# Performance work log

Measured on AMD Instinct MI355X. Metric: run time of the kernel, lower is better.

Reference implementation:

```python
"""Hybrid decoder residual block (Griffin-style gated parallel mixers).

Inputs:  x (BATCH, SEQ, D_MODEL) float32 plus per-layer parameters (leading DEPTH axis).
Output:  (BATCH, SEQ, D_MODEL) float32.

Per layer:
  h  = RMSNorm(x)
  p  = h @ w_in  -> columns split into [SWA q | SWA k | SWA v | MLA q-latent | MLA kv-latent | MLA rope-key | gate_swa | gate_mla]
  A  = sliding-window GQA (window 128) with learned per-head sinks, rotary on full head dim, banded 128-blocks
  B  = multi-head latent attention (low-rank q / kv, decoupled rotary key), causal, swept in 128-query blocks
  y  = sigmoid(gate_swa) * (A @ w_o_swa) + sigmoid(gate_mla) * (B @ w_o_mla)
  x  = x + y @ w_out
  x  = x + SwiGLU(RMSNorm(x))
final RMSNorm.
"""
import jax, jax.numpy as jnp
from jax import lax
import numpy as np

D_MODEL = 1024
BATCH = 8
SEQ = 4096
DEPTH = 1

EPS = 1e-6
ROPE_THETA = 10000.0
BLOCK = 128

HEAD_DIM = 64
SWA_HEADS = 8
SWA_KV_HEADS = 2
SWA_GROUP = SWA_HEADS // SWA_KV_HEADS
WINDOW = 128

MLA_HEADS = 8
MLA_NOPE_DIM = 64
MLA_ROPE_DIM = 32
MLA_V_DIM = 64
MLA_QK_DIM = MLA_NOPE_DIM + MLA_ROPE_DIM
Q_LORA_RANK = 384
KV_LORA_RANK = 256

D_FF = -(-8 * D_MODEL // (3 * 256)) * 256

IN_SIZES = [
    SWA_HEADS * HEAD_DIM,
    SWA_KV_HEADS * HEAD_DIM,
    SWA_KV_HEADS * HEAD_DIM,
    Q_LORA_RANK,
    KV_LORA_RANK,
    MLA_ROPE_DIM,
    D_MODEL,
    D_MODEL,
]
IN_WIDTH = int(sum(IN_SIZES))
IN_OFFSETS = [int(v) for v in np.cumsum(IN_SIZES)[:-1]]


def rmsnorm(x, g):
    xf = x.astype(jnp.float32)
    xf = xf * lax.rsqrt(jnp.mean(xf * xf, axis=-1, keepdims=True) + EPS)
    return (xf * g.astype(jnp.float32)).astype(x.dtype)


def rope_tables(seq, dim):
    inv = ROPE_THETA ** (-jnp.arange(0, dim, 2, dtype=jnp.float32) / dim)
    ang = jnp.arange(seq, dtype=jnp.float32)[:, None] * inv[None, :]
    return jnp.cos(ang)[:, None, :], jnp.sin(ang)[:, None, :]


def apply_rope(x, cos, sin):
    xf = x.astype(jnp.float32)
    x1, x2 = jnp.split(xf, 2, axis=-1)
    out = jnp.concatenate([x1 * cos - x2 * sin, x2 * cos + x1 * sin], axis=-1)
    return out.astype(x.dtype)


def swa_sink_attention(q, k, v, sinks):
    B, S = q.shape[0], q.shape[1]
    nb = S // BLOCK
    qb = q.reshape(B, nb, BLOCK, SWA_KV_HEADS, SWA_GROUP, HEAD_DIM)

    def band(t):
        tp = jnp.pad(t, ((0, 0), (BLOCK, 0), (0, 0), (0, 0)))
        tb = tp.reshape(B, nb + 1, BLOCK, SWA_KV_HEADS, HEAD_DIM)
        return jnp.concatenate([tb[:, :-1], tb[:, 1:]], axis=2)

    kw, vw = band(k), band(v)
    s = jnp.einsum('bnqhgd,bnkhd->bnhgqk', qb, kw,
                   preferred_element_type=jnp.float32) * (HEAD_DIM ** -0.5)
    qi = jnp.arange(BLOCK)[:, None]
    kj = jnp.arange(2 * BLOCK)[None, :]
    diff = qi - kj + BLOCK
    band_ok = (diff >= 0) & (diff < WINDOW)
    kpos = jnp.arange(nb)[:, None] * BLOCK + kj - BLOCK
    mask = band_ok[None] & (kpos >= 0)[:, None, :]
    s = jnp.where(mask[None, :, None, None], s, -jnp.inf)
    sink = sinks.astype(jnp.float32).reshape(1, 1, SWA_KV_HEADS, SWA_GROUP, 1, 1)
    m = jnp.maximum(jnp.max(s, axis=-1, keepdims=True), sink)
    p = jnp.exp(s - m)
    denom = jnp.sum(p, axis=-1, keepdims=True) + jnp.exp(sink - m)
    p = (p / denom).astype(v.dtype)
    o = jnp.einsum('bnhgqk,bnkhd->bnqhgd', p, vw)
    return o.reshape(B, S, SWA_HEADS * HEAD_DIM)


def mla_attention(q_nope, q_rope, k_nope, k_rope, v):
    B, S = q_nope.shape[0], q_nope.shape[1]
    nb = S // BLOCK
    scale = MLA_QK_DIM ** -0.5
    kpos = jnp.arange(S)

    def to_blocks(t):
        return jnp.moveaxis(t.reshape(B, nb, BLOCK, *t.shape[2:]), 1, 0)

    def one_block(args):
        qn, qr, n = args
        s = (jnp.einsum('bqhd,bkhd->bhqk', qn, k_nope, preferred_element_type=jnp.float32)
             + jnp.einsum('bqhr,bkr->bhqk', qr, k_rope, preferred_element_type=jnp.float32)) * scale
        qpos = n * BLOCK + jnp.arange(BLOCK)
        causal = kpos[None, :] <= qpos[:, None]
        s = jnp.where(causal[None, None], s, -jnp.inf)
        p = jax.nn.softmax(s, axis=-1).astype(v.dtype)
        return jnp.einsum('bhqk,bkhd->bqhd', p, v)

    o = lax.map(one_block, (to_blocks(q_nope), to_blocks(q_rope), jnp.arange(nb)))
    return jnp.moveaxis(o, 0, 1).reshape(B, S, MLA_HEADS * MLA_V_DIM)


def setup_inputs(seed: int = 0) -> dict:
    key = jax.random.key(seed)
    ks = jax.random.split(key, 17)
    f32 = jnp.float32

    def w(k, shape, fan_in):
        return jax.random.normal(k, shape, f32) * (fan_in ** -0.5)

    def gain(k, shape):
        return 1.0 + 0.02 * jax.random.normal(k, shape, f32)

    L = DEPTH
    return {
        "x": jax.random.normal(ks[0], (BATCH, SEQ, D_MODEL), f32),
        "mix_norm_g": gain(ks[1], (L, D_MODEL)),
        "w_in": w(ks[2], (L, D_MODEL, IN_WIDTH), D_MODEL),
        "swa_sinks": 0.5 * jax.random.normal(ks[3], (L, SWA_HEADS), f32),
        "q_norm_g": gain(ks[4], (L, Q_LORA_RANK)),
        "w_uq": w(ks[5], (L, Q_LORA_RANK, MLA_HEADS * MLA_QK_DIM), Q_LORA_RANK),
        "kv_norm_g": gain(ks[6], (L, KV_LORA_RANK)),
        "w_ukv": w(ks[7], (L, KV_LORA_RANK, MLA_HEADS * (MLA_NOPE_DIM + MLA_V_DIM)), KV_LORA_RANK),
        "w_o_swa": w(ks[8], (L, SWA_HEADS * HEAD_DIM, D_MODEL), SWA_HEADS * HEAD_DIM),
        "w_o_mla": w(ks[9], (L, MLA_HEADS * MLA_V_DIM, D_MODEL), MLA_HEADS * MLA_V_DIM),
        "w_out": w(ks[10], (L, D_MODEL, D_MODEL), D_MODEL),
        "ffn_norm_g": gain(ks[11], (L, D_MODEL)),
        "w_gate": w(ks[12], (L, D_MODEL, D_FF), D_MODEL),
        "w_up": w(ks[13], (L, D_MODEL, D_FF), D_MODEL),
        "w_down": w(ks[14], (L, D_FF, D_MODEL), D_FF),
        "final_norm_g": gain(ks[15], (D_MODEL,)),
    }


def reference(x, mix_norm_g, w_in, swa_sinks, q_norm_g, w_uq, kv_norm_g, w_ukv,
              w_o_swa, w_o_mla, w_out, ffn_norm_g, w_gate, w_up, w_down, final_norm_g):
    B, S = x.shape[0], x.shape[1]
    cos_a, sin_a = rope_tables(S, HEAD_DIM)
    cos_b, sin_b = rope_tables(S, MLA_ROPE_DIM)

    for l in range(DEPTH):
        h = rmsnorm(x, mix_norm_g[l])
        proj = h @ w_in[l]
        qa, ka, va, q_lat, kv_lat, k_r, g_a, g_b = jnp.split(proj, IN_OFFSETS, axis=-1)

        qa = apply_rope(qa.reshape(B, S, SWA_HEADS, HEAD_DIM), cos_a, sin_a)
        ka = apply_rope(ka.reshape(B, S, SWA_KV_HEADS, HEAD_DIM), cos_a, sin_a)
        va = va.reshape(B, S, SWA_KV_HEADS, HEAD_DIM)
        o_a = swa_sink_attention(qa, ka, va, swa_sinks[l])

        cq = rmsnorm(q_lat, q_norm_g[l])
        qb = (cq @ w_uq[l]).reshape(B, S, MLA_HEADS, MLA_QK_DIM)
        q_nope, q_rope = jnp.split(qb, [MLA_NOPE_DIM], axis=-1)
        q_rope = apply_rope(q_rope, cos_b, sin_b)
        ckv = rmsnorm(kv_lat, kv_norm_g[l])
        kvb = (ckv @ w_ukv[l]).reshape(B, S, MLA_HEADS, MLA_NOPE_DIM + MLA_V_DIM)
        k_nope, vb = jnp.split(kvb, [MLA_NOPE_DIM], axis=-1)
        k_rope = apply_rope(k_r[:, :, None, :], cos_b, sin_b)[:, :, 0, :]
        o_b = mla_attention(q_nope, q_rope, k_nope, k_rope, vb)

        y = jax.nn.sigmoid(g_a) * (o_a @ w_o_swa[l]) + jax.nn.sigmoid(g_b) * (o_b @ w_o_mla[l])
        x = x + y @ w_out[l]

        h = rmsnorm(x, ffn_norm_g[l])
        x = x + (jax.nn.silu(h @ w_gate[l]) * (h @ w_up[l])) @ w_down[l]

    return rmsnorm(x, final_norm_g)
```

## Files before the change

### kernel.hip

```cpp
#include <hip/hip_runtime.h>
#include <hip/hip_cooperative_groups.h>
#include <cstdio>
#include <cstdint>
namespace cg = cooperative_groups;

#ifndef MK_N_LAUNCHES
#define MK_N_LAUNCHES 1
#endif

#define LAS __attribute__((address_space(3)))
#define GAS __attribute__((address_space(1)))
typedef unsigned short bf16_t;
typedef short bf16x8 __attribute__((ext_vector_type(8)));
typedef short s16x4 __attribute__((ext_vector_type(4)));
typedef float f32x2 __attribute__((ext_vector_type(2)));
typedef float f32x4 __attribute__((ext_vector_type(4)));
typedef float f32x16 __attribute__((ext_vector_type(16)));
typedef unsigned u32x2 __attribute__((ext_vector_type(2)));
typedef unsigned u32x4 __attribute__((ext_vector_type(4)));
typedef __bf16 bf16x2_t __attribute__((ext_vector_type(2)));

constexpr int NB = 8, SEQ = 4096, T = NB * SEQ, DM = 1024, DFF = 2816;
constexpr int INW = 3488, NV1 = 3584;
constexpr int O_QA = 0, O_KA = 512, O_VA = 640, O_QL = 768, O_KVL = 1152, O_KR = 1408, O_GA = 1440, O_GB = 2464;
constexpr float EPS = 1e-6f;
constexpr float LOG2E = 1.4426950408889634f;
constexpr float QA_SCALE = 0.125f * LOG2E;
constexpr float QM_SCALE = 0.10206207261596577f * LOG2E;

constexpr size_t MiB = 1u << 20;
constexpr size_t WS_W1T = 0 * MiB, WS_WUQT = 7 * MiB, WS_WUKVT = 8 * MiB, WS_WOT = 9 * MiB, WS_WOUTT = 11 * MiB, WS_WGUT = 13 * MiB, WS_WDT = 24 * MiB;
constexpr size_t WS_TAB = 30 * MiB;
constexpr size_t WS_SSQ = 32 * MiB;
constexpr size_t WS_XN = 38 * MiB;
constexpr size_t WS_SG = 102 * MiB;
constexpr size_t WS_QA = 230 * MiB;
constexpr size_t WS_KA = 262 * MiB, WS_VA = 270 * MiB;
constexpr size_t WS_QLAT = 278 * MiB, WS_KVLAT = 302 * MiB;
constexpr size_t WS_QM = 318 * MiB, WS_KM = 366 * MiB;
constexpr size_t WS_VM = 414 * MiB, WS_OB = 446 * MiB;
constexpr size_t WS_CTL = 478 * MiB, CTL_BYTES = 16384;
constexpr size_t WS_END = 479 * MiB;
constexpr size_t WS_Y = WS_QM;
constexpr size_t WS_HDN = WS_SG;
static_assert(WS_HDN + (size_t)T * DFF * 2 <= WS_QLAT && WS_Y + (size_t)T * DM * 2 <= WS_VM, "overlays");

constexpr int NWAVES = 8;
constexpr int RING_BYTES = 131072, MISC_OFF = RING_BYTES + 320, LDS_BYTES = 147456;

__device__ __forceinline__ unsigned cvtpk(float lo, float hi) { f32x2 v = {lo, hi}; bf16x2_t b = __builtin_convertvector(v, bf16x2_t); return __builtin_bit_cast(unsigned, b); }
__device__ __forceinline__ u32x4 pack8(f32x4 a, f32x4 b) { u32x4 w; w.x = cvtpk(a[0], a[1]); w.y = cvtpk(a[2], a[3]); w.z = cvtpk(b[0], b[1]); w.w = cvtpk(b[2], b[3]); return w; }
__device__ __forceinline__ u32x2 pack4(f32x4 a) { u32x2 w; w.x = cvtpk(a[0], a[1]); w.y = cvtpk(a[2], a[3]); return w; }
__device__ __forceinline__ float bf_lo(unsigned w) { return __uint_as_float(w << 16); }
__device__ __forceinline__ float bf_hi(unsigned w) { return __uint_as_float(w & 0xffff0000u); }
__device__ __forceinline__ float sigmoidf_fast(float x) { return __builtin_amdgcn_rcpf(1.0f + __builtin_amdgcn_exp2f(-x * LOG2E)); }
__device__ __forceinline__ float wave_sum(float v) {
#pragma unroll
    for (int o = 1; o < 64; o <<= 1) v += __shfl_xor(v, o);
    return v;
}
__device__ __forceinline__ float sumsq4(f32x4 a) { return (a[0] * a[0] + a[1] * a[1]) + (a[2] * a[2] + a[3] * a[3]); }

namespace pg8 {
constexpr int BM = 256, BK = 64, HALF = 128, HTB = HALF * BK * 2, STAGE_BYTES = 8 * HTB, NXCD = 8, WGM = 8;
__host__ __device__ __forceinline__ int lds_byte(int r, int c) { const int st = (r >> 4) * 2 + (c >> 5), rr = r & 15, cc = c & 31, ob = rr * 64 + cc * 2; return st * 1024 + (ob ^ (((ob >> 9) & 1) << 5)); }
__host__ __device__ __forceinline__ void stage_rc(int b, int& R, int& C) { const int st = b / 1024, sb = b % 1024, swz = sb ^ (((sb >> 9) & 1) << 5); R = (st >> 1) * 16 + swz / 64; C = (st & 1) * 32 + (swz % 64) / 2; }
// ... 321 lines not shown
    const float* SSQ; bf16_t* HDN;
    __device__ __forceinline__ void operator()(f32x4 (&acc)[2][2][4][2], const Unit& u, int wr, int wc, int fr, int fq) const {
        const int rbase = u.pm * 256 + wr * 64 + fr, cb = u.pn * 128 + 32 * wc + 8 * fq;
#pragma unroll
        for (int ai = 0; ai < 2; ++ai)
#pragma unroll
            for (int m = 0; m < 4; ++m) {
                const int r = rbase + ai * 128 + m * 16;
                float ss = 0.f;
#pragma unroll
                for (int i = 0; i < 4; ++i) { const f32x4 s4 = *(const f32x4*)(SSQ + (size_t)r * 16 + 4 * i); ss += (s4[0] + s4[1]) + (s4[2] + s4[3]); }
                const float rs = __builtin_amdgcn_rsqf(ss * (1.0f / 1024.0f) + EPS);
                f32x4 h0, h1;
#pragma unroll
                for (int e = 0; e < 4; ++e) {
                    const float g0 = acc[ai][0][m][0][e] * rs, g1 = acc[ai][0][m][1][e] * rs;
                    h0[e] = g0 * sigmoidf_fast(g0) * (acc[ai][1][m][0][e] * rs); h1[e] = g1 * sigmoidf_fast(g1) * (acc[ai][1][m][1][e] * rs);
                }
                *(u32x4*)(HDN + (size_t)r * DFF + cb) = pack8(h0, h1);
            }
    }
};
struct EpiRes2 {
    float* OUT; float* SSQ;
    __device__ __forceinline__ void operator()(f32x4 (&acc)[2][2][4][2], const Unit& u, int wr, int wc, int fr, int fq) const {
        const int rbase = u.pm * 256 + wr * 64 + fr, cb = u.pn * 256 + 32 * wc + 8 * fq;
#pragma unroll
        for (int ai = 0; ai < 2; ++ai)
#pragma unroll
            for (int m = 0; m < 4; ++m) {
                const int r = rbase + ai * 128 + m * 16; float q = 0.f;
#pragma unroll
                for (int bj = 0; bj < 2; ++bj) {
                    const size_t o = (size_t)r * 1024 + cb + 128 * bj;
                    const f32x4 v0 = *(const f32x4*)(OUT + o) + acc[ai][bj][m][0], v1 = *(const f32x4*)(OUT + o + 4) + acc[ai][bj][m][1];
                    *(f32x4*)(OUT + o) = v0; *(f32x4*)(OUT + o + 4) = v1;
                    q += sumsq4(v0) + sumsq4(v1);
                }
                q += __shfl_xor(q, 16); q += __shfl_xor(q, 32);
                if (fq == 0) SSQ[(size_t)r * 16 + 4 * u.pn + wc] = q;
            }
    }
};

namespace att {
constexpr int KSLOT = 12288, VSLOT = 8192;
constexpr int LDS_K = 0, LDS_V = 2 * KSLOT, LDS_WS = LDS_V + 2 * VSLOT, LDS_OST = LDS_WS + NWAVES * 256, LDS_TOTAL = LDS_OST + NWAVES * 4096;
static_assert(LDS_TOTAL <= RING_BYTES, "attention LDS");
__device__ __forceinline__ int crow(int r, int hi) { return (r & 3) + 8 * (r >> 2) + 4 * hi; }
__device__ __forceinline__ void glds16(const void* g, unsigned lds_base) {
    unsigned sv; asm volatile("s_mov_b32 %0, m0\n\ts_mov_b32 m0, %2\n\ts_nop 0\n\tglobal_load_lds_dwordx4 %1, off\n\ts_mov_b32 m0, %0" : "=&s"(sv) : "v"(g), "s"(lds_base) : "memory"); }
#define ATT_WAIT_BAR() asm volatile("s_waitcnt vmcnt(0) lgkmcnt(0)\n\ts_barrier" ::: "memory")
#define MX3(a, b, c) __builtin_fmaxf(__builtin_fmaxf((a), (b)), (c))
__device__ __forceinline__ float rowmax(const f32x16& p0, const f32x16& p1) {
    float a = MX3(p0[0], p0[1], p1[0]), b = MX3(p0[2], p0[3], p1[1]); a = MX3(a, p1[2], p1[3]);
#pragma unroll
    for (int r = 4; r < 16; r += 4) { a = MX3(a, p0[r], p0[r + 1]); b = MX3(b, p0[r + 2], p0[r + 3]); a = MX3(a, p1[r], p1[r + 1]); b = MX3(b, p1[r + 2], p1[r + 3]); }
    float m = __builtin_fmaxf(a, b); auto rr = __builtin_amdgcn_permlane32_swap(__float_as_uint(m), __float_as_uint(m), false, false);
    return __builtin_fmaxf(__uint_as_float(rr[0]), __uint_as_float(rr[1])); }
typedef short v4i16_t __attribute__((ext_vector_type(4)));
__device__ __forceinline__ s16x4 vtr(const LAS char* p) { return __builtin_bit_cast(s16x4, __builtin_amdgcn_ds_read_tr16_b64_v4i16((LAS v4i16_t*)p)); }

template <int DQK, bool SWA>
__device__ __forceinline__ void unit(const bf16_t* Qw, int qpitch, const bf16_t* Kb, int kpitch, const bf16_t* Vb, int vpitch, bf16_t* Ow, int opitch,
                                     int pos0, int t0, int t1, int band_from, float m_init, float l_init, LAS unsigned char* lds) {
    constexpr int NKS = DQK / 16, NCH = DQK / 8;
    const int tid = threadIdx.x, lane = tid & 63, r32 = lane & 31, hi = lane >> 5; const int wid = __builtin_amdgcn_readfirstlane(tid >> 6);
    const unsigned lds0 = (unsigned)(uintptr_t)lds;
    LAS float* wsf = (LAS float*)(lds + LDS_WS) + wid * 64;
    const bf16_t* ksrc = Kb + (size_t)lane * kpitch + wid * 8;
    const bf16_t* vsrc = Vb + (size_t)(16 * (wid & 3) + (lane >> 2)) * vpitch + (wid >> 2) * 32 + (lane & 3) * 8;
    const unsigned kdst = lds0 + LDS_K + wid * 1024, vdst = lds0 + LDS_V + wid * 1024;
#define ATT_DMA(t, s) do { glds16(ksrc + (size_t)(t) * 64 * kpitch, (unsigned)__builtin_amdgcn_readfirstlane(kdst + (s) * KSLOT)); \
        if (NCH > 8 && wid + 8 < NCH) glds16(ksrc + (size_t)(t) * 64 * kpitch + 64, (unsigned)__builtin_amdgcn_readfirstlane(kdst + (s) * KSLOT + 8192)); \
        glds16(vsrc + (size_t)(t) * 64 * vpitch, (unsigned)__builtin_amdgcn_readfirstlane(vdst + (s) * VSLOT)); } while (0)
    ATT_DMA(t0, 0);
    bf16x8 qr[NKS];
#pragma unroll
    for (int d0 = 0; d0 < NKS; ++d0) qr[d0] = *(const bf16x8*)(Qw + (size_t)r32 * qpitch + d0 * 16 + hi * 8);
    float mrun = m_init, l_reg = (hi == 0) ? l_init : 0.f; f32x16 o[2]; o[0] = f32x16{}; o[1] = f32x16{};
    const int qpos = pos0 + r32;
    int slot = 0;
    for (int t = t0; t < t1; ++t) {
        ATT_WAIT_BAR();
        if (t + 1 < t1) ATT_DMA(t + 1, slot ^ 1);
        const LAS unsigned char* kb = lds + LDS_K + slot * KSLOT + hi * 1024 + r32 * 16;
        f32x16 p0 = f32x16{}, p1 = f32x16{};
#pragma unroll
        for (int d0 = 0; d0 < NKS; ++d0) {
            const bf16x8 b0 = *(const LAS bf16x8*)(kb + d0 * 2048), b1 = *(const LAS bf16x8*)(kb + d0 * 2048 + 512);
            p0 = __builtin_amdgcn_mfma_f32_32x32x16_bf16(b0, qr[d0], p0, 0, 0, 0);
            p1 = __builtin_amdgcn_mfma_f32_32x32x16_bf16(b1, qr[d0], p1, 0, 0, 0);
        }
        if (SWA || t >= band_from) {
            const int kb0 = t * 64 + 4 * hi;
#pragma unroll
            for (int r = 0; r < 16; ++r) {
                const int kv = kb0 + (r & 3) + 8 * (r >> 2);
                bool ok0 = kv <= qpos, ok1 = kv + 32 <= qpos;
                if (SWA) { ok0 = ok0 && (kv > qpos - 128); ok1 = ok1 && (kv + 32 > qpos - 128); }
                if (!ok0) p0[r] = -__builtin_inff(); if (!ok1) p1[r] = -__builtin_inff();
            }
        }
        const float rm = rowmax(p0, p1);
        const float mnew = __builtin_fmaxf(mrun, rm);
        if (__any(mnew > mrun)) {
            const float f = __builtin_amdgcn_exp2f(mrun - mnew);
            l_reg *= f; mrun = mnew;
            if (hi == 0) wsf[r32] = f;
#pragma unroll
            for (int r = 0; r < 16; ++r) { const float fr_ = wsf[crow(r, hi)]; o[0][r] *= fr_; o[1][r] *= fr_; }
        }
        float sacc = 0.f;
#pragma unroll
        for (int r = 0; r < 16; ++r) { p0[r] = __builtin_amdgcn_exp2f(p0[r] - mrun); p1[r] = __builtin_amdgcn_exp2f(p1[r] - mrun); sacc += p0[r] + p1[r]; }
        l_reg += sacc;
        u32x4 pw[4];
        pw[0] = (u32x4){cvtpk(p0[0], p0[1]), cvtpk(p0[2], p0[3]), cvtpk(p0[4], p0[5]), cvtpk(p0[6], p0[7])};
        pw[1] = (u32x4){cvtpk(p0[8], p0[9]), cvtpk(p0[10], p0[11]), cvtpk(p0[12], p0[13]), cvtpk(p0[14], p0[15])};
        pw[2] = (u32x4){cvtpk(p1[0], p1[1]), cvtpk(p1[2], p1[3]), cvtpk(p1[4], p1[5]), cvtpk(p1[6], p1[7])};
        pw[3] = (u32x4){cvtpk(p1[8], p1[9]), cvtpk(p1[10], p1[11]), cvtpk(p1[12], p1[13]), cvtpk(p1[14], p1[15])};
        const LAS char* vp = (const LAS char*)(lds + LDS_V + slot * VSLOT) + ((lane >> 4) & 1) * 32 + (lane & 3) * 8 + (4 * hi + ((lane & 15) >> 2)) * 64;
#pragma unroll
        for (int d0 = 0; d0 < 2; ++d0)
#pragma unroll
            for (int ks = 0; ks < 4; ++ks) {
                const s16x4 lo = vtr(vp + d0 * 4096 + ks * 1024), hh = vtr(vp + d0 * 4096 + ks * 1024 + 512);
                const bf16x8 vf = (bf16x8){lo[0], lo[1], lo[2], lo[3], hh[0], hh[1], hh[2], hh[3]};
                o[d0] = __builtin_amdgcn_mfma_f32_32x32x16_bf16(__builtin_bit_cast(bf16x8, pw[ks]), vf, o[d0], 0, 0, 0);
            }
        slot ^= 1;
    }
    { auto rr = __builtin_amdgcn_permlane32_swap(__float_as_uint(l_reg), __float_as_uint(l_reg), false, false); l_reg = __uint_as_float(rr[0]) + __uint_as_float(rr[1]); }
    if (hi == 0) wsf[32 + r32] = l_reg;
    float rli[16];
#pragma unroll
    for (int r = 0; r < 16; ++r) rli[r] = __builtin_amdgcn_rcpf(wsf[32 + crow(r, hi)]);
    LAS bf16_t* stg = (LAS bf16_t*)(lds + LDS_OST) + wid * 2048;
#pragma unroll
    for (int r = 0; r < 16; ++r) { const int orow = crow(r, hi);
#pragma unroll
        for (int d0 = 0; d0 < 2; ++d0) stg[orow * 64 + d0 * 32 + r32] = (bf16_t)(cvtpk(o[d0][r] * rli[r], 0.f) & 0xffffu); }
    asm volatile("s_waitcnt lgkmcnt(0)" ::: "memory");
#pragma unroll
    for (int i = 0; i < 4; ++i) { const int row = i * 8 + (lane >> 3), ch = lane & 7; const u32x4 v = *(const LAS u32x4*)(stg + row * 64 + ch * 8); *(u32x4*)(Ow + (size_t)row * opitch + ch * 8) = v; }
    asm volatile("s_waitcnt lgkmcnt(0)\n\ts_barrier" ::: "memory");
#undef ATT_DMA
}
#undef MX3
}

#define XB_TMO      128
#define XB_XCNT(j)  (256  + 64 * (j))
#define XB_XSUB(j)  (1280 + 64 * (j))
#define XB_XGEN(j)  (2304 + 64 * (j))
#define XB_TOP      3328
#define XB_TOPGEN   3392
#define XCD_BAR_WORDS 3456
#define XB_SPIN_CAP (1u << 18)
__device__ __forceinline__ unsigned xb_ld(unsigned* p)              { return __hip_atomic_load(p, __ATOMIC_RELAXED, __HIP_MEMORY_SCOPE_AGENT); }
__device__ __forceinline__ unsigned xb_add(unsigned* p, unsigned v) { return __hip_atomic_fetch_add(p, v, __ATOMIC_RELAXED, __HIP_MEMORY_SCOPE_AGENT); }
__device__ __forceinline__ unsigned xb_xcc_id() { return (unsigned)__builtin_amdgcn_s_getreg((3 << 11) | 20) & 0xFu; }
#define XB_SPIN(cond, bar) do { unsigned _sp = 0; while (cond) { __builtin_amdgcn_s_sleep(1); \
    if ((++_sp & 255u) == 0u) { if (xb_ld(&(bar)[XB_TMO])) break; if (_sp > XB_SPIN_CAP) { atomicAdd(&(bar)[XB_TMO], 1u); break; } } } } while (0)
struct XcdBarrier { unsigned* bar; unsigned x; volatile LAS unsigned* st; };
__device__ __forceinline__ XcdBarrier xcd_barrier_post(unsigned* bar, volatile LAS unsigned* st) {
    XcdBarrier b; b.bar = bar; b.x = xb_xcc_id(); b.st = st;
    if (threadIdx.x == 0) (void)xb_add(&bar[XB_XCNT(b.x)], 1u);
    return b;
}
// ... 68 lines not shown
        u32x4 o; o.x = cvtpk(s[0 * 33], s[1 * 33]); o.y = cvtpk(s[2 * 33], s[3 * 33]); o.z = cvtpk(s[4 * 33], s[5 * 33]); o.w = cvtpk(s[6 * 33], s[7 * 33]);
        *(u32x4*)(dst + (size_t)n * ldd + k0 + 8 * c) = o; }
    asm volatile("s_waitcnt lgkmcnt(0)" ::: "memory");
}

__device__ __forceinline__ void tr_item(const float* W, int ldw, int sc, const float* gain, int k0, bf16_t* dst, int ldd, LAS float* scr, int lane) {
    if (gain) tr_item_t<true>(W, ldw, sc, gain, k0, dst, ldd, scr, lane); else tr_item_t<false>(W, ldw, sc, gain, k0, dst, ldd, scr, lane);
}

__global__ void __launch_bounds__(NWAVES * 64, 2) fwd_kernel(Args args) {
    extern __shared__ __attribute__((aligned(16))) unsigned char lds_raw[];
    LAS unsigned char* lds = (LAS unsigned char*)lds_raw;
    const int tid = threadIdx.x, lane = tid & 63, wave = __builtin_amdgcn_readfirstlane(tid >> 6);
    const int G = gridDim.x, bx = blockIdx.x;
    const int vcu = (G % 8 == 0) ? (bx % 8) * (G / 8) + bx / 8 : bx;
    unsigned char* ws = args.ws;
    const float* X = args.in[0]; float* OUT = args.out;
    bf16_t* W1T = (bf16_t*)(ws + WS_W1T); bf16_t* WUQT = (bf16_t*)(ws + WS_WUQT); bf16_t* WUKVT = (bf16_t*)(ws + WS_WUKVT); bf16_t* WOT = (bf16_t*)(ws + WS_WOT);
    bf16_t* WOUTT = (bf16_t*)(ws + WS_WOUTT); bf16_t* WGUT = (bf16_t*)(ws + WS_WGUT); bf16_t* WDT = (bf16_t*)(ws + WS_WDT);
    float* cosA = (float*)(ws + WS_TAB); float* sinA = cosA + SEQ * 32; float* cosB = sinA + SEQ * 32; float* sinB = cosB + SEQ * 16;
    float* SSQ_Q = (float*)(ws + WS_SSQ); float* SSQ_KV = SSQ_Q + (size_t)T * 8; float* SSQ_X1 = SSQ_KV + (size_t)T * 4; float* SSQ_X2 = SSQ_X1 + (size_t)T * 16;
    bf16_t* XN = (bf16_t*)(ws + WS_XN); bf16_t* SG = (bf16_t*)(ws + WS_SG); bf16_t* QA = (bf16_t*)(ws + WS_QA); bf16_t* KA = (bf16_t*)(ws + WS_KA); bf16_t* VA = (bf16_t*)(ws + WS_VA);
    bf16_t* QLAT = (bf16_t*)(ws + WS_QLAT); bf16_t* KVLAT = (bf16_t*)(ws + WS_KVLAT); bf16_t* QM = (bf16_t*)(ws + WS_QM); bf16_t* KM = (bf16_t*)(ws + WS_KM);
    bf16_t* VM = (bf16_t*)(ws + WS_VM); bf16_t* OB = (bf16_t*)(ws + WS_OB); bf16_t* Y = (bf16_t*)(ws + WS_Y); bf16_t* HDN = (bf16_t*)(ws + WS_HDN);
    const int lo = args.ph_lo, hi = args.ph_hi;
#ifndef PHASE_MASK
#define PHASE_MASK 0x1ff
#endif
#define IN(k) (((PHASE_MASK >> (k)) & 1) && lo <= (k) && (k) < hi)
#if MK_N_LAUNCHES == 1
    for (int u = tid; u < 32; u += NWAVES * 64) ((LAS unsigned*)(lds + MISC_OFF))[u] = 0u;
    __syncthreads();
    const XcdBarrier bar = xcd_barrier_post((unsigned*)(ws + WS_CTL), (volatile LAS unsigned*)(lds + MISC_OFF) + 8);
#define GRID_BAR() xcd_barrier(bar)
#else
#define GRID_BAR() do {} while (0)
#endif

    if (IN(0)) {
        LAS float* scr = (LAS float*)(lds + wave * 16384);
        const int gw = vcu * NWAVES + wave, NGW = G * NWAVES;
        constexpr int I_W1 = (DM / 64) * (NV1 / 32), I_UQ = (384 / 64) * (768 / 32), I_UKV = (256 / 64) * (1024 / 32), I_O = (512 / 64) * (1024 / 32), I_OUT = (DM / 64) * (DM / 32),
                      I_GU = (DM / 64) * (2 * DFF / 32), I_D = (DFF / 64) * (DM / 32);
        constexpr int NITEMS = I_W1 + I_UQ + I_UKV + 2 * I_O + I_OUT + I_GU + I_D;
        const int ln = lane & 31;
        for (int it = gw; it < NITEMS; it += NGW) {
            int r = it;
            if (r < I_W1) { const int nblk = NV1 / 32, kb = r / nblk, nb = r % nblk; tr_item(args.in[2], INW, src_w1(nb * 32 + ln), nullptr, kb * 64, W1T + (size_t)nb * 32 * DM, DM, scr, lane); continue; } r -= I_W1;
            if (r < I_UQ) { const int nblk = 768 / 32, kb = r / nblk, nb = r % nblk; tr_item(args.in[5], 768, src_uq(nb * 32 + ln), args.in[4], kb * 64, WUQT + (size_t)nb * 32 * 384, 384, scr, lane); continue; } r -= I_UQ;
            if (r < I_UKV) { const int nblk = 1024 / 32, kb = r / nblk, nb = r % nblk; tr_item(args.in[7], 1024, src_ukv(nb * 32 + ln), args.in[6], kb * 64, WUKVT + (size_t)nb * 32 * 256, 256, scr, lane); continue; } r -= I_UKV;
            if (r < I_O) { const int nblk = 1024 / 32, kb = r / nblk, nb = r % nblk; tr_item(args.in[8], DM, nb * 32 + ln, nullptr, kb * 64, WOT + (size_t)nb * 32 * 1024, 1024, scr, lane); continue; } r -= I_O;
            if (r < I_O) { const int nblk = 1024 / 32, kb = r / nblk, nb = r % nblk; tr_item(args.in[9], DM, nb * 32 + ln, nullptr, kb * 64, WOT + (size_t)nb * 32 * 1024 + 512, 1024, scr, lane); continue; } r -= I_O;
            if (r < I_OUT) { const int nblk = DM / 32, kb = r / nblk, nb = r % nblk; tr_item(args.in[10], DM, nb * 32 + ln, nullptr, kb * 64, WOUTT + (size_t)nb * 32 * DM, DM, scr, lane); continue; } r -= I_OUT;
            if (r < I_GU) { const int nblk = 2 * DFF / 32, kb = r / nblk, nb = r % nblk; const int v = nb * 32, pn = v >> 8, bj = (v >> 7) & 1, c = 128 * pn + (v & 127) + ln;
                            tr_item(bj ? args.in[13] : args.in[12], DFF, c, args.in[11], kb * 64, WGUT + (size_t)v * DM, DM, scr, lane); continue; } r -= I_GU;
            { const int nblk = DM / 32, kb = r / nblk, nb = r % nblk; tr_item(args.in[14], DM, nb * 32 + ln, nullptr, kb * 64, WDT + (size_t)nb * 32 * DFF, DFF, scr, lane); }
        }
        for (int i = (vcu * NWAVES + wave) * 64 + lane; i < SEQ * 32; i += G * NWAVES * 64) {
            { const int p = i >> 5, j = i & 31; const double a = (double)p * pow(10000.0, -(double)j / 32.0); cosA[i] = (float)cos(a); sinA[i] = (float)sin(a); }
            if (i < SEQ * 16) { const int p = i >> 4, j = i & 15; const double a = (double)p * pow(10000.0, -(double)j / 16.0); cosB[i] = (float)cos(a); sinB[i] = (float)sin(a); }
        }
        const float* g1 = args.in[1];
        f32x4 gv[4];
#pragma unroll
        for (int j = 0; j < 4; ++j) gv[j] = *(const f32x4*)(g1 + 4 * lane + 256 * j);
        for (int m = gw; m < T; m += NGW) {
            const f32x4* xr = (const f32x4*)(X + (size_t)m * DM) + lane;
            f32x4 v[4]; float s = 0.f;
#pragma unroll
            for (int j = 0; j < 4; ++j) { v[j] = xr[64 * j]; s += sumsq4(v[j]); }
            const float rs = 1.0f / sqrtf(wave_sum(s) * (1.0f / DM) + EPS);
            u32x2* o8 = (u32x2*)(XN + (size_t)m * DM) + lane;
#pragma unroll
            for (int j = 0; j < 4; ++j) o8[64 * j] = pack4(v[j] * rs * gv[j]);
        }
        if (IN(1)) GRID_BAR();
    }

    if (IN(1)) {
        pg8::Gemm g{XN, W1T, DM, DM, DM};
        pg8::SchedPlain S{{}, g}; S.o.init(T / 256, NV1 / 256, G, bx);
        EpiProj E{QA, KA, VA, QLAT, KVLAT, KM, SG, SSQ_Q, SSQ_KV, cosA, sinA, cosB, sinB};
        pg8::gemm_phase<EpiProj, pg8::SchedPlain, true, true>(lds, DM, DM, DM, S, E);
        if (IN(2)) GRID_BAR();
    }

    if (IN(2)) {
        { pg8::Gemm g{QLAT, WUQT, 384, 384, 384};
          pg8::SchedPlain S{{}, g}; S.o.init(T / 256, 3, G, bx);
          EpiUQ E{QM, SSQ_Q, cosB, sinB};
          pg8::gemm_phase<EpiUQ, pg8::SchedPlain, true, true>(lds, 384, 384, 384, S, E); }
        { pg8::Gemm g{KVLAT, WUKVT, 256, 256, 256};
          pg8::SchedPlain S{{}, g}; S.o.init(T / 256, 4, G, (G - 1) - bx);
          EpiUKV E{KM, VM, SSQ_KV};
          pg8::gemm_phase<EpiUKV, pg8::SchedPlain, true, true>(lds, 256, 256, 256, S, E); }
        if (IN(3)) GRID_BAR();
    }

    if (IN(3)) {
        const float* sinks = args.in[3];
        for (int base = vcu; base < 256; base += G) {
            const int bh = base >> 2, s = base & 3, b = bh >> 3, h = bh & 7;
            for (int i = 0; i < 4; ++i) {
                const int qb = (i == 0) ? s : (i == 1) ? 7 - s : (i == 2) ? 8 + s : 15 - s;
                const size_t row0 = (size_t)b * SEQ;
                const int q0 = qb * 256 + wave * 32;
                att::unit<96, false>(QM + (row0 + q0) * 768 + h * 96, 768, KM + row0 * 768 + h * 96, 768, VM + row0 * 512 + h * 64, 512,
                                     OB + (row0 + q0) * 512 + h * 64, 512, q0, 0, 4 * qb + 4, 4 * qb, -1e30f, 0.f, lds);
            }
        }
        for (int base = vcu; base < 256; base += G) {
            const int bk = base >> 4, b = bk >> 1, kvh = bk & 1;
            for (int i = 0; i < 4; ++i) {
                const int blk = (base & 15) + 16 * i;
                const size_t row0 = (size_t)b * SEQ;
                const int hq = 4 * kvh + (wave >> 1), q0 = 64 * blk + 32 * (wave & 1);
                const int t0 = blk >= 2 ? blk - 2 : 0;
                const float sk = sinks[hq] * LOG2E;
                att::unit<64, true>(QA + (row0 + q0) * 512 + hq * 64, 512, KA + row0 * 128 + kvh * 64, 128, VA + row0 * 128 + kvh * 64, 128,
                                    QA + (row0 + q0) * 512 + hq * 64, 512, q0, t0, blk + 1, 0, sk, 1.0f, lds);
            }
        }
        if (IN(4)) GRID_BAR();
    }

    if (IN(4)) {
        pg8::SchedPair S{{}, QA, OB, WOT, 512, 1024, 512}; S.o.init(T / 256, 4, G, bx);
        EpiGate E{SG, Y};
        pg8::gemm_phase<EpiGate, pg8::SchedPair, true, true>(lds, 512, 1024, 512, S, E);
        if (IN(5)) GRID_BAR();
    }

    if (IN(5)) {
        pg8::Gemm g{Y, WOUTT, DM, DM, DM};
        pg8::SchedPlain S{{}, g}; S.o.init(T / 256, 4, G, bx);
        EpiRes1 E{X, OUT, XN, SSQ_X1};
        pg8::gemm_phase<EpiRes1, pg8::SchedPlain, true, true>(lds, DM, DM, DM, S, E);
        if (IN(6)) GRID_BAR();
    }

    if (IN(6)) {
        pg8::Gemm g{XN, WGUT, DM, DM, DM};
        pg8::SchedPlain S{{}, g}; S.o.init(T / 256, 22, G, bx);
        EpiSwiglu E{SSQ_X1, HDN};
        pg8::gemm_phase<EpiSwiglu, pg8::SchedPlain, true, true>(lds, DM, DM, DM, S, E);
        if (IN(7)) GRID_BAR();
    }

    if (IN(7)) {
        pg8::Gemm g{HDN, WDT, DFF, DFF, DFF};
        pg8::SchedPlain S{{}, g}; S.o.init(T / 256, 4, G, bx);
        EpiRes2 E{OUT, SSQ_X2};
        pg8::gemm_phase<EpiRes2, pg8::SchedPlain, true, true>(lds, DFF, DFF, DFF, S, E);
        if (IN(8)) GRID_BAR();
    }

    if (IN(8)) {
        const int gw = vcu * NWAVES + wave, NGW = G * NWAVES;
        const float* gf = args.in[15];
        f32x4 gv[4];
#pragma unroll
        for (int j = 0; j < 4; ++j) gv[j] = *(const f32x4*)(gf + 4 * lane + 256 * j);
        for (int m = gw; m < T; m += NGW) {
            float ss = 0.f;
#pragma unroll
            for (int i = 0; i < 4; ++i) { const f32x4 s4 = *(const f32x4*)(SSQ_X2 + (size_t)m * 16 + 4 * i); ss += (s4[0] + s4[1]) + (s4[2] + s4[3]); }
            const float rs = 1.0f / sqrtf(ss * (1.0f / DM) + EPS);
            f32x4* xr = (f32x4*)(OUT + (size_t)m * DM) + lane;
#pragma unroll
            for (int j = 0; j < 4; ++j) xr[64 * j] = xr[64 * j] * rs * gv[j];
        }
    }
#undef IN
#undef GRID_BAR
}

extern "C" void kernel_launch(void* const* d_in, const int* in_sizes, int n_in, void* d_out, int out_size, void* d_ws, size_t ws_size, hipStream_t stream) {
    static int grid = 0;
    if (grid == 0) {
        if (n_in != 16 || out_size != T * DM || ws_size < WS_END) { fprintf(stderr, "kernel_launch: unexpected shapes (n_in %d out %d ws %zu, need ws >= %zu)\n", n_in, out_size, ws_size, (size_t)WS_END); grid = -1; return; }
        int dev = 0, cus = 0, per_cu = 0;
        hipGetDevice(&dev); hipDeviceGetAttribute(&cus, hipDeviceAttributeMultiprocessorCount, dev);
        if (hipFuncSetAttribute((const void*)fwd_kernel, hipFuncAttributeMaxDynamicSharedMemorySize, LDS_BYTES) != hipSuccess) { fprintf(stderr, "kernel_launch: hipFuncSetAttribute failed\n"); grid = -1; return; }
        if (hipOccupancyMaxActiveBlocksPerMultiprocessor(&per_cu, (const void*)fwd_kernel, NWAVES * 64, LDS_BYTES) != hipSuccess || per_cu < 1) { fprintf(stderr, "kernel_launch: occupancy query says %d\n", per_cu); per_cu = 1; }
        (void)hipGetLastError();
        grid = cus;
        fprintf(stderr, "kernel_launch: grid %d (cus %d, per_cu %d)\n", grid, cus, per_cu);
    }
    if (grid < 0) return;
    Args a{};
    for (int i = 0; i < 16; ++i) a.in[i] = (const float*)d_in[i];
    a.out = (float*)d_out; a.ws = (unsigned char*)d_ws;
#if MK_N_LAUNCHES == 1
// ... 10 lines not shown
```

Baseline: 1.443 ms.

## Pipeline attention K/V loads with triple V buffering and lazy softmax rescale

Restructures the attention inner loop so that QK MFMAs for the current tile run before the barrier, and staggers the barrier placement between early and late waves. V gets three LDS slots so the DMA can prefetch two tiles ahead. The online softmax now folds the running max into the MFMA accumulator initialisation and only rescales when the max grows past a threshold. SWA output and the second residual are written to separate buffers so inputs are not overwritten in place. It also adds REP_* macros for repeating phases during profiling. The threshold rescale can lose precision, and the extra workspace raises the required workspace size.

```diff
diff --git a/kernel.hip b/kernel.hip
--- a/kernel.hip
+++ b/kernel.hip
@@ -4,6 +4,39 @@
 #include <cstdint>
 namespace cg = cooperative_groups;
 
+#ifndef REP_P0
+#define REP_P0 1
+#endif
+#ifndef REP_P1
+#define REP_P1 1
+#endif
+#ifndef REP_P2
+#define REP_P2 1
+#endif
+#ifndef REP_MLA
+#define REP_MLA 1
+#endif
+#ifndef REP_SWA
+#define REP_SWA 1
+#endif
+#ifndef REP_P7
+#define REP_P7 1
+#endif
+#ifndef REP_P8
+#define REP_P8 1
+#endif
+#ifndef REP_BAR
+#define REP_BAR 1
+#endif
+#ifndef REP_P4
+#define REP_P4 1
+#endif
+#ifndef REP_P5
+#define REP_P5 1
+#endif
+#ifndef REP_P6
+#define REP_P6 1
+#endif
 #ifndef MK_N_LAUNCHES
 #define MK_N_LAUNCHES 1
 #endif
@@ -40,8 +73,10 @@
 constexpr size_t WS_QM = 318 * MiB, WS_KM = 366 * MiB;
 constexpr size_t WS_VM = 414 * MiB, WS_OB = 446 * MiB;
 constexpr size_t WS_CTL = 478 * MiB, CTL_BYTES = 16384;
-constexpr size_t WS_END = 479 * MiB;
+constexpr size_t WS_OA = 479 * MiB;
+constexpr size_t WS_END = 511 * MiB;
 constexpr size_t WS_Y = WS_QM;
+constexpr size_t WS_X2 = WS_QLAT;
 constexpr size_t WS_HDN = WS_SG;
 static_assert(WS_HDN + (size_t)T * DFF * 2 <= WS_QLAT && WS_Y + (size_t)T * DM * 2 <= WS_VM, "overlays");
 
@@ -409,7 +444,7 @@
     }
 };
 struct EpiRes2 {
-    float* OUT; float* SSQ;
+    const float* X1; float* OUT; float* SSQ;
     __device__ __forceinline__ void operator()(f32x4 (&acc)[2][2][4][2], const Unit& u, int wr, int wc, int fr, int fq) const {
         const int rbase = u.pm * 256 + wr * 64 + fr, cb = u.pn * 256 + 32 * wc + 8 * fq;
 #pragma unroll
@@ -420,7 +455,7 @@
 #pragma unroll
                 for (int bj = 0; bj < 2; ++bj) {
                     const size_t o = (size_t)r * 1024 + cb + 128 * bj;
-                    const f32x4 v0 = *(const f32x4*)(OUT + o) + acc[ai][bj][m][0], v1 = *(const f32x4*)(OUT + o + 4) + acc[ai][bj][m][1];
+                    const f32x4 v0 = *(const f32x4*)(X1 + o) + acc[ai][bj][m][0], v1 = *(const f32x4*)(X1 + o + 4) + acc[ai][bj][m][1];
                     *(f32x4*)(OUT + o) = v0; *(f32x4*)(OUT + o + 4) = v1;
                     q += sumsq4(v0) + sumsq4(v1);
                 }
@@ -431,9 +466,10 @@
 };
 
 namespace att {
-constexpr int KSLOT = 12288, VSLOT = 8192;
-constexpr int LDS_K = 0, LDS_V = 2 * KSLOT, LDS_WS = LDS_V + 2 * VSLOT, LDS_OST = LDS_WS + NWAVES * 256, LDS_TOTAL = LDS_OST + NWAVES * 4096;
+constexpr int KSLOT = 12288, VSLOT = 8192, NKSL = 2, NVSL = 3;
+constexpr int LDS_K = 0, LDS_V = NKSL * KSLOT, LDS_WS = LDS_V + NVSL * VSLOT, LDS_OST = LDS_WS + NWAVES * 256, LDS_TOTAL = LDS_OST + NWAVES * 4096;
 static_assert(LDS_TOTAL <= RING_BYTES, "attention LDS");
+constexpr float THR = 6.0f;
 __device__ __forceinline__ int crow(int r, int hi) { return (r & 3) + 8 * (r >> 2) + 4 * hi; }
 __device__ __forceinline__ void glds16(const void* g, unsigned lds_base) {
     unsigned sv; asm volatile("s_mov_b32 %0, m0\n\ts_mov_b32 m0, %2\n\ts_nop 0\n\tglobal_load_lds_dwordx4 %1, off\n\ts_mov_b32 m0, %0" : "=&s"(sv) : "v"(g), "s"(lds_base) : "memory"); }
@@ -452,71 +488,75 @@
 __device__ __forceinline__ void unit(const bf16_t* Qw, int qpitch, const bf16_t* Kb, int kpitch, const bf16_t* Vb, int vpitch, bf16_t* Ow, int opitch,
                                      int pos0, int t0, int t1, int band_from, float m_init, float l_init, LAS unsigned char* lds) {
     constexpr int NKS = DQK / 16, NCH = DQK / 8;
+    constexpr bool FIRST_REF = !SWA;
     const int tid = threadIdx.x, lane = tid & 63, r32 = lane & 31, hi = lane >> 5; const int wid = __builtin_amdgcn_readfirstlane(tid >> 6);
+    const bool late = wid >= 4;
     const unsigned lds0 = (unsigned)(uintptr_t)lds;
     LAS float* wsf = (LAS float*)(lds + LDS_WS) + wid * 64;
     const bf16_t* ksrc = Kb + (size_t)lane * kpitch + wid * 8;
     const bf16_t* vsrc = Vb + (size_t)(16 * (wid & 3) + (lane >> 2)) * vpitch + (wid >> 2) * 32 + (lane & 3) * 8;
     const unsigned kdst = lds0 + LDS_K + wid * 1024, vdst = lds0 + LDS_V + wid * 1024;
-#define ATT_DMA(t, s) do { glds16(ksrc + (size_t)(t) * 64 * kpitch, (unsigned)__builtin_amdgcn_readfirstlane(kdst + (s) * KSLOT)); \
-        if (NCH > 8 && wid + 8 < NCH) glds16(ksrc + (size_t)(t) * 64 * kpitch + 64, (unsigned)__builtin_amdgcn_readfirstlane(kdst + (s) * KSLOT + 8192)); \
-        glds16(vsrc + (size_t)(t) * 64 * vpitch, (unsigned)__builtin_amdgcn_readfirstlane(vdst + (s) * VSLOT)); } while (0)
-    ATT_DMA(t0, 0);
+#define ATT_DMA(t, ks, vs) do { glds16(ksrc + (size_t)(t) * 64 * kpitch, (unsigned)__builtin_amdgcn_readfirstlane(kdst + (ks) * KSLOT)); \
+        if (NCH > 8 && wid + 8 < NCH) glds16(ksrc + (size_t)(t) * 64 * kpitch + 64, (unsigned)__builtin_amdgcn_readfirstlane(kdst + (ks) * KSLOT + 8192)); \
+        glds16(vsrc + (size_t)(t) * 64 * vpitch, (unsigned)__builtin_amdgcn_readfirstlane(vdst + (vs) * VSLOT)); } while (0)
+    ATT_DMA(t0, 0, 0);
     bf16x8 qr[NKS];
 #pragma unroll
     for (int d0 = 0; d0 < NKS; ++d0) qr[d0] = *(const bf16x8*)(Qw + (size_t)r32 * qpitch + d0 * 16 + hi * 8);
-    float mrun = m_init, l_reg = (hi == 0) ? l_init : 0.f; f32x16 o[2]; o[0] = f32x16{}; o[1] = f32x16{};
+    float mrun = FIRST_REF ? 0.f : m_init, l_reg = (hi == 0) ? l_init : 0.f; f32x16 o[2]; o[0] = f32x16{}; o[1] = f32x16{};
+    f32x16 negm;
+#pragma unroll
+    for (int r = 0; r < 16; ++r) negm[r] = -mrun;
+    asm volatile("" : "+v"(negm));
     const int qpos = pos0 + r32;
-    int slot = 0;
+    f32x16 p0, p1;
+    const LAS char* vlane = (const LAS char*)(lds + LDS_V) + ((lane >> 4) & 1) * 32 + (lane & 3) * 8 + (4 * hi + ((lane & 15) >> 2)) * 64;
+    const LAS unsigned char* klane = lds + LDS_K + hi * 1024 + r32 * 16;
+
+#define ATT_QK(ks) do { const LAS unsigned char* kb_ = klane + (ks) * KSLOT; \
+        _Pragma("unroll") for (int d0 = 0; d0 < NKS; ++d0) { \
+            const bf16x8 b0 = *(const LAS bf16x8*)(kb_ + d0 * 2048), b1 = *(const LAS bf16x8*)(kb_ + d0 * 2048 + 512); \
+            if (d0 == 0) { p0 = __builtin_amdgcn_mfma_f32_32x32x16_bf16(b0, qr[0], negm, 0, 0, 0); p1 = __builtin_amdgcn_mfma_f32_32x32x16_bf16(b1, qr[0], negm, 0, 0, 0); } \
+            else { p0 = __builtin_amdgcn_mfma_f32_32x32x16_bf16(b0, qr[d0], p0, 0, 0, 0); p1 = __builtin_amdgcn_mfma_f32_32x32x16_bf16(b1, qr[d0], p1, 0, 0, 0); } } } while (0)
+#define ATT_SMPV(tt, vs) do { \
+        if (SWA || (tt) >= band_from) { const int kb0 = (tt) * 64 + 4 * hi; \
+            _Pragma("unroll") for (int r = 0; r < 16; ++r) { const int kv = kb0 + (r & 3) + 8 * (r >> 2); \
+                bool ok0 = kv <= qpos, ok1 = kv + 32 <= qpos; if (SWA) { ok0 = ok0 && (kv > qpos - 128); ok1 = ok1 && (kv + 32 > qpos - 128); } \
+                if (!ok0) p0[r] = -__builtin_inff(); if (!ok1) p1[r] = -__builtin_inff(); } } \
+        const float rm = rowmax(p0, p1); \
+        const bool first_ = FIRST_REF && (tt) == t0; \
+        if (first_ || __any(rm > THR)) { \
+            const float dl = first_ ? rm : __builtin_fmaxf(rm, 0.f); mrun += dl; \
+            _Pragma("unroll") for (int r = 0; r < 16; ++r) { p0[r] -= dl; p1[r] -= dl; } \
+            _Pragma("unroll") for (int r = 0; r < 16; ++r) negm[r] = -mrun; \
+            asm volatile("" : "+v"(negm)); \
+            if (!first_) { const float f = __builtin_amdgcn_exp2f(-dl); l_reg *= f; if (hi == 0) wsf[r32] = f; \
+                _Pragma("unroll") for (int r = 0; r < 16; ++r) { const float fr_ = wsf[crow(r, hi)]; o[0][r] *= fr_; o[1][r] *= fr_; } } } \
+        float sacc = 0.f; \
+        _Pragma("unroll") for (int r = 0; r < 16; ++r) { p0[r] = __builtin_amdgcn_exp2f(p0[r]); p1[r] = __builtin_amdgcn_exp2f(p1[r]); sacc += p0[r] + p1[r]; } \
+        l_reg += sacc; \
+        u32x4 pw[4]; \
+        pw[0] = (u32x4){cvtpk(p0[0], p0[1]), cvtpk(p0[2], p0[3]), cvtpk(p0[4], p0[5]), cvtpk(p0[6], p0[7])}; \
+        pw[1] = (u32x4){cvtpk(p0[8], p0[9]), cvtpk(p0[10], p0[11]), cvtpk(p0[12], p0[13]), cvtpk(p0[14], p0[15])}; \
+        pw[2] = (u32x4){cvtpk(p1[0], p1[1]), cvtpk(p1[2], p1[3]), cvtpk(p1[4], p1[5]), cvtpk(p1[6], p1[7])}; \
+        pw[3] = (u32x4){cvtpk(p1[8], p1[9]), cvtpk(p1[10], p1[11]), cvtpk(p1[12], p1[13]), cvtpk(p1[14], p1[15])}; \
+        const LAS char* vp = vlane + (vs) * VSLOT; \
+        _Pragma("unroll") for (int d0 = 0; d0 < 2; ++d0) _Pragma("unroll") for (int ks_ = 0; ks_ < 4; ++ks_) { \
+            const s16x4 lo = vtr(vp + d0 * 4096 + ks_ * 1024), hh = vtr(vp + d0 * 4096 + ks_ * 1024 + 512); \
+            const bf16x8 vf = (bf16x8){lo[0], lo[1], lo[2], lo[3], hh[0], hh[1], hh[2], hh[3]}; \
+            o[d0] = __builtin_amdgcn_mfma_f32_32x32x16_bf16(__builtin_bit_cast(bf16x8, pw[ks_]), vf, o[d0], 0, 0, 0); } } while (0)
+
+    ATT_WAIT_BAR();
+    if (t0 + 1 < t1) ATT_DMA(t0 + 1, 1, 1);
+    int ks = 0, vs = 0;
+#pragma unroll 1
     for (int t = t0; t < t1; ++t) {
-        ATT_WAIT_BAR();
-        if (t + 1 < t1) ATT_DMA(t + 1, slot ^ 1);
-        const LAS unsigned char* kb = lds + LDS_K + slot * KSLOT + hi * 1024 + r32 * 16;
-        f32x16 p0 = f32x16{}, p1 = f32x16{};
-#pragma unroll
-        for (int d0 = 0; d0 < NKS; ++d0) {
-            const bf16x8 b0 = *(const LAS bf16x8*)(kb + d0 * 2048), b1 = *(const LAS bf16x8*)(kb + d0 * 2048 + 512);
-            p0 = __builtin_amdgcn_mfma_f32_32x32x16_bf16(b0, qr[d0], p0, 0, 0, 0);
-            p1 = __builtin_amdgcn_mfma_f32_32x32x16_bf16(b1, qr[d0], p1, 0, 0, 0);
-        }
-        if (SWA || t >= band_from) {
-            const int kb0 = t * 64 + 4 * hi;
-#pragma unroll
-            for (int r = 0; r < 16; ++r) {
-                const int kv = kb0 + (r & 3) + 8 * (r >> 2);
-                bool ok0 = kv <= qpos, ok1 = kv + 32 <= qpos;
-                if (SWA) { ok0 = ok0 && (kv > qpos - 128); ok1 = ok1 && (kv + 32 > qpos - 128); }
-                if (!ok0) p0[r] = -__builtin_inff(); if (!ok1) p1[r] = -__builtin_inff();
-            }
-        }
-        const float rm = rowmax(p0, p1);
-        const float mnew = __builtin_fmaxf(mrun, rm);
-        if (__any(mnew > mrun)) {
-            const float f = __builtin_amdgcn_exp2f(mrun - mnew);
-            l_reg *= f; mrun = mnew;
-            if (hi == 0) wsf[r32] = f;
-#pragma unroll
-            for (int r = 0; r < 16; ++r) { const float fr_ = wsf[crow(r, hi)]; o[0][r] *= fr_; o[1][r] *= fr_; }
-        }
-        float sacc = 0.f;
-#pragma unroll
-        for (int r = 0; r < 16; ++r) { p0[r] = __builtin_amdgcn_exp2f(p0[r] - mrun); p1[r] = __builtin_amdgcn_exp2f(p1[r] - mrun); sacc += p0[r] + p1[r]; }
-        l_reg += sacc;
-        u32x4 pw[4];
-        pw[0] = (u32x4){cvtpk(p0[0], p0[1]), cvtpk(p0[2], p0[3]), cvtpk(p0[4], p0[5]), cvtpk(p0[6], p0[7])};
-        pw[1] = (u32x4){cvtpk(p0[8], p0[9]), cvtpk(p0[10], p0[11]), cvtpk(p0[12], p0[13]), cvtpk(p0[14], p0[15])};
-        pw[2] = (u32x4){cvtpk(p1[0], p1[1]), cvtpk(p1[2], p1[3]), cvtpk(p1[4], p1[5]), cvtpk(p1[6], p1[7])};
-        pw[3] = (u32x4){cvtpk(p1[8], p1[9]), cvtpk(p1[10], p1[11]), cvtpk(p1[12], p1[13]), cvtpk(p1[14], p1[15])};
-        const LAS char* vp = (const LAS char*)(lds + LDS_V + slot * VSLOT) + ((lane >> 4) & 1) * 32 + (lane & 3) * 8 + (4 * hi + ((lane & 15) >> 2)) * 64;
-#pragma unroll
-        for (int d0 = 0; d0 < 2; ++d0)
-#pragma unroll
-            for (int ks = 0; ks < 4; ++ks) {
-                const s16x4 lo = vtr(vp + d0 * 4096 + ks * 1024), hh = vtr(vp + d0 * 4096 + ks * 1024 + 512);
-                const bf16x8 vf = (bf16x8){lo[0], lo[1], lo[2], lo[3], hh[0], hh[1], hh[2], hh[3]};
-                o[d0] = __builtin_amdgcn_mfma_f32_32x32x16_bf16(__builtin_bit_cast(bf16x8, pw[ks]), vf, o[d0], 0, 0, 0);
-            }
-        slot ^= 1;
+        const int ksn = ks ^ 1, vsn = (vs == NVSL - 1) ? 0 : vs + 1, vsnn = (vsn == NVSL - 1) ? 0 : vsn + 1;
+        ATT_QK(ks);
+        if (late && t + 1 < t1) { ATT_WAIT_BAR(); if (t + 2 < t1) ATT_DMA(t + 2, ks, vsnn); }
+        ATT_SMPV(t, vs);
+        if (!late && t + 1 < t1) { ATT_WAIT_BAR(); if (t + 2 < t1) ATT_DMA(t + 2, ks, vsnn); }
+        ks = ksn; vs = vsn;
     }
     { auto rr = __builtin_amdgcn_permlane32_swap(__float_as_uint(l_reg), __float_as_uint(l_reg), false, false); l_reg = __uint_as_float(rr[0]) + __uint_as_float(rr[1]); }
     if (hi == 0) wsf[32 + r32] = l_reg;
@@ -533,6 +573,8 @@
     for (int i = 0; i < 4; ++i) { const int row = i * 8 + (lane >> 3), ch = lane & 7; const u32x4 v = *(const LAS u32x4*)(stg + row * 64 + ch * 8); *(u32x4*)(Ow + (size_t)row * opitch + ch * 8) = v; }
     asm volatile("s_waitcnt lgkmcnt(0)\n\ts_barrier" ::: "memory");
 #undef ATT_DMA
+#undef ATT_QK
+#undef ATT_SMPV
 }
 #undef MX3
 }
@@ -647,7 +689,7 @@
     float* SSQ_Q = (float*)(ws + WS_SSQ); float* SSQ_KV = SSQ_Q + (size_t)T * 8; float* SSQ_X1 = SSQ_KV + (size_t)T * 4; float* SSQ_X2 = SSQ_X1 + (size_t)T * 16;
     bf16_t* XN = (bf16_t*)(ws + WS_XN); bf16_t* SG = (bf16_t*)(ws + WS_SG); bf16_t* QA = (bf16_t*)(ws + WS_QA); bf16_t* KA = (bf16_t*)(ws + WS_KA); bf16_t* VA = (bf16_t*)(ws + WS_VA);
     bf16_t* QLAT = (bf16_t*)(ws + WS_QLAT); bf16_t* KVLAT = (bf16_t*)(ws + WS_KVLAT); bf16_t* QM = (bf16_t*)(ws + WS_QM); bf16_t* KM = (bf16_t*)(ws + WS_KM);
-    bf16_t* VM = (bf16_t*)(ws + WS_VM); bf16_t* OB = (bf16_t*)(ws + WS_OB); bf16_t* Y = (bf16_t*)(ws + WS_Y); bf16_t* HDN = (bf16_t*)(ws + WS_HDN);
+    bf16_t* VM = (bf16_t*)(ws + WS_VM); bf16_t* OB = (bf16_t*)(ws + WS_OB); bf16_t* OA = (bf16_t*)(ws + WS_OA); bf16_t* Y = (bf16_t*)(ws + WS_Y); bf16_t* HDN = (bf16_t*)(ws + WS_HDN); float* X2 = (float*)(ws + WS_X2);
     const int lo = args.ph_lo, hi = args.ph_hi;
 #ifndef PHASE_MASK
 #define PHASE_MASK 0x1ff
@@ -657,12 +699,13 @@
     for (int u = tid; u < 32; u += NWAVES * 64) ((LAS unsigned*)(lds + MISC_OFF))[u] = 0u;
     __syncthreads();
     const XcdBarrier bar = xcd_barrier_post((unsigned*)(ws + WS_CTL), (volatile LAS unsigned*)(lds + MISC_OFF) + 8);
-#define GRID_BAR() xcd_barrier(bar)
+#define GRID_BAR() do { for (int rb_ = 0; rb_ < REP_BAR; ++rb_) xcd_barrier(bar); } while (0)
 #else
 #define GRID_BAR() do {} while (0)
 #endif
 
     if (IN(0)) {
+      for (int rep_ = 0; rep_ < REP_P0; ++rep_) {
         LAS float* scr = (LAS float*)(lds + wave * 16384);
         const int gw = vcu * NWAVES + wave, NGW = G * NWAVES;
         constexpr int I_W1 = (DM / 64) * (NV1 / 32), I_UQ = (384 / 64) * (768 / 32), I_UKV = (256 / 64) * (1024 / 32), I_O = (512 / 64) * (1024 / 32), I_OUT = (DM / 64) * (DM / 32),
@@ -699,6 +742,7 @@
 #pragma unroll
             for (int j = 0; j < 4; ++j) o8[64 * j] = pack4(v[j] * rs * gv[j]);
         }
+      }
         if (IN(1)) GRID_BAR();
     }
 
@@ -707,6 +751,7 @@
         pg8::SchedPlain S{{}, g}; S.o.init(T / 256, NV1 / 256, G, bx);
         EpiProj E{QA, KA, VA, QLAT, KVLAT, KM, SG, SSQ_Q, SSQ_KV, cosA, sinA, cosB, sinB};
         pg8::gemm_phase<EpiProj, pg8::SchedPlain, true, true>(lds, DM, DM, DM, S, E);
+        if (REP_P1 > 1) pg8::gemm_phase<EpiProj, pg8::SchedPlain, true, true>(lds, DM, DM, DM, S, E);
         if (IN(2)) GRID_BAR();
     }
 
@@ -714,16 +759,19 @@
         { pg8::Gemm g{QLAT, WUQT, 384, 384, 384};
           pg8::SchedPlain S{{}, g}; S.o.init(T / 256, 3, G, bx);
           EpiUQ E{QM, SSQ_Q, cosB, sinB};
-          pg8::gemm_phase<EpiUQ, pg8::SchedPlain, true, true>(lds, 384, 384, 384, S, E); }
+          pg8::gemm_phase<EpiUQ, pg8::SchedPlain, true, true>(lds, 384, 384, 384, S, E);
+          if (REP_P2 > 1) pg8::gemm_phase<EpiUQ, pg8::SchedPlain, true, true>(lds, 384, 384, 384, S, E); }
         { pg8::Gemm g{KVLAT, WUKVT, 256, 256, 256};
           pg8::SchedPlain S{{}, g}; S.o.init(T / 256, 4, G, (G - 1) - bx);
           EpiUKV E{KM, VM, SSQ_KV};
-          pg8::gemm_phase<EpiUKV, pg8::SchedPlain, true, true>(lds, 256, 256, 256, S, E); }
+          pg8::gemm_phase<EpiUKV, pg8::SchedPlain, true, true>(lds, 256, 256, 256, S, E);
+          if (REP_P2 > 1) pg8::gemm_phase<EpiUKV, pg8::SchedPlain, true, true>(lds, 256, 256, 256, S, E); }
         if (IN(3)) GRID_BAR();
     }
 
     if (IN(3)) {
         const float* sinks = args.in[3];
+        for (int rep_ = 0; rep_ < REP_MLA; ++rep_)
         for (int base = vcu; base < 256; base += G) {
             const int bh = base >> 2, s = base & 3, b = bh >> 3, h = bh & 7;
             for (int i = 0; i < 4; ++i) {
@@ -734,6 +782,7 @@
                                      OB + (row0 + q0) * 512 + h * 64, 512, q0, 0, 4 * qb + 4, 4 * qb, -1e30f, 0.f, lds);
             }
         }
+        for (int rep_ = 0; rep_ < REP_SWA; ++rep_)
         for (int base = vcu; base < 256; base += G) {
             const int bk = base >> 4, b = bk >> 1, kvh = bk & 1;
             for (int i = 0; i < 4; ++i) {
@@ -743,16 +792,16 @@
                 const int t0 = blk >= 2 ? blk - 2 : 0;
                 const float sk = sinks[hq] * LOG2E;
                 att::unit<64, true>(QA + (row0 + q0) * 512 + hq * 64, 512, KA + row0 * 128 + kvh * 64, 128, VA + row0 * 128 + kvh * 64, 128,
-                                    QA + (row0 + q0) * 512 + hq * 64, 512, q0, t0, blk + 1, 0, sk, 1.0f, lds);
+                                    OA + (row0 + q0) * 512 + hq * 64, 512, q0, t0, blk + 1, 0, sk, 1.0f, lds);
             }
         }
         if (IN(4)) GRID_BAR();
     }
 
     if (IN(4)) {
-        pg8::SchedPair S{{}, QA, OB, WOT, 512, 1024, 512}; S.o.init(T / 256, 4, G, bx);
+        pg8::SchedPair S{{}, OA, OB, WOT, 512, 1024, 512}; S.o.init(T / 256, 4, G, bx);
         EpiGate E{SG, Y};
-        pg8::gemm_phase<EpiGate, pg8::SchedPair, true, true>(lds, 512, 1024, 512, S, E);
+        for (int rep_ = 0; rep_ < REP_P4; ++rep_) pg8::gemm_phase<EpiGate, pg8::SchedPair, true, true>(lds, 512, 1024, 512, S, E);
         if (IN(5)) GRID_BAR();
     }
 
@@ -760,7 +809,7 @@
         pg8::Gemm g{Y, WOUTT, DM, DM, DM};
         pg8::SchedPlain S{{}, g}; S.o.init(T / 256, 4, G, bx);
         EpiRes1 E{X, OUT, XN, SSQ_X1};
-        pg8::gemm_phase<EpiRes1, pg8::SchedPlain, true, true>(lds, DM, DM, DM, S, E);
+        for (int rep_ = 0; rep_ < REP_P5; ++rep_) pg8::gemm_phase<EpiRes1, pg8::SchedPlain, true, true>(lds, DM, DM, DM, S, E);
         if (IN(6)) GRID_BAR();
     }
 
@@ -768,15 +817,16 @@
         pg8::Gemm g{XN, WGUT, DM, DM, DM};
         pg8::SchedPlain S{{}, g}; S.o.init(T / 256, 22, G, bx);
         EpiSwiglu E{SSQ_X1, HDN};
-        pg8::gemm_phase<EpiSwiglu, pg8::SchedPlain, true, true>(lds, DM, DM, DM, S, E);
+        for (int rep_ = 0; rep_ < REP_P6; ++rep_) pg8::gemm_phase<EpiSwiglu, pg8::SchedPlain, true, true>(lds, DM, DM, DM, S, E);
         if (IN(7)) GRID_BAR();
     }
 
     if (IN(7)) {
         pg8::Gemm g{HDN, WDT, DFF, DFF, DFF};
         pg8::SchedPlain S{{}, g}; S.o.init(T / 256, 4, G, bx);
-        EpiRes2 E{OUT, SSQ_X2};
+        EpiRes2 E{OUT, X2, SSQ_X2};
         pg8::gemm_phase<EpiRes2, pg8::SchedPlain, true, true>(lds, DFF, DFF, DFF, S, E);
+        if (REP_P7 > 1) pg8::gemm_phase<EpiRes2, pg8::SchedPlain, true, true>(lds, DFF, DFF, DFF, S, E);
         if (IN(8)) GRID_BAR();
     }
 
@@ -786,14 +836,15 @@
         f32x4 gv[4];
 #pragma unroll
         for (int j = 0; j < 4; ++j) gv[j] = *(const f32x4*)(gf + 4 * lane + 256 * j);
+        for (int rep_ = 0; rep_ < REP_P8; ++rep_)
         for (int m = gw; m < T; m += NGW) {
             float ss = 0.f;
 #pragma unroll
             for (int i = 0; i < 4; ++i) { const f32x4 s4 = *(const f32x4*)(SSQ_X2 + (size_t)m * 16 + 4 * i); ss += (s4[0] + s4[1]) + (s4[2] + s4[3]); }
             const float rs = 1.0f / sqrtf(ss * (1.0f / DM) + EPS);
-            f32x4* xr = (f32x4*)(OUT + (size_t)m * DM) + lane;
-#pragma unroll
-            for (int j = 0; j < 4; ++j) xr[64 * j] = xr[64 * j] * rs * gv[j];
+            const f32x4* xr = (const f32x4*)(X2 + (size_t)m * DM) + lane; f32x4* orow = (f32x4*)(OUT + (size_t)m * DM) + lane;
+#pragma unroll
+            for (int j = 0; j < 4; ++j) orow[64 * j] = xr[64 * j] * rs * gv[j];
         }
     }
 #undef IN
```

Measured after the change: 1.397 ms. -3.1%, faster.
